# Kernel tuning notes

Hardware: AMD Instinct MI355X
Metric: run time of the kernel (lower is better)

Reference implementation:

```python
"""Hybrid bidirectional encoder layer (Hymba-style parallel head groups) applied to two request batches with shared weights.

Inputs:  x_prompt (BATCH, SEQ, D_MODEL), x_sample (DEC_BATCH, DEC_SEQ, D_MODEL), per-layer weights stacked on a leading DEPTH axis.
Outputs: (y_prompt (BATCH, SEQ, D_MODEL), y_sample (DEC_BATCH, DEC_SEQ, D_MODEL)).

Per layer:
  h = RMSNorm(x); one combined input projection -> [q_A | k_A | v_A | q_B | k_B | v_B]
  mixer A: LongNet mixture of dilated sliding-window attentions, (window, dilation) in (128,1),(512,4),(2048,16),
           keys at offsets +-d, +-2d, ... up to window/2 on each side plus self, taken by stride; the three results are
           merged with weights proportional to their softmax denominators. QK-norm, ALiBi on true distance.
  mixer B: banded grouped-query attention, |t-s| <= 128, learned per-head sink logit, QK-norm, ALiBi.
  each mixer output is RMS-normalised, concatenated and passed through one output projection; residual add.
  channel mixer: RMSNorm -> up-projection (gate|value) -> centred depthwise conv (width 3) -> SiLU(gate)*value -> down; residual add.
"""
import jax, jax.numpy as jnp
from jax import lax
import numpy as np

D_MODEL = 1024
BATCH = 1
SEQ = 16384
DEPTH = 1
DEC_BATCH = 16
DEC_SEQ = 2048

HEAD_DIM = 64
N_HEADS_A = 8
N_HEADS_B = 8
N_KV_B = 2
WIDTH_A = N_HEADS_A * HEAD_DIM
WIDTH_B = N_HEADS_B * HEAD_DIM
KV_WIDTH_B = N_KV_B * HEAD_DIM
MIX_WIDTH = WIDTH_A + WIDTH_B
IN_WIDTH = 3 * WIDTH_A + WIDTH_B + 2 * KV_WIDTH_B
DILATED_CONFIGS = ((128, 1), (512, 4), (2048, 16))
WINDOW_B = 128
D_FF = 2816
CONV_WIDTH = 3
EPS = 1e-6
NEG_INF = -1e30


def alibi_slopes():
    n = N_HEADS_A + N_HEADS_B
    h = np.arange(1, n + 1, dtype=np.float32)
    s = np.exp2(-8.0 * h / n).astype(np.float32)
    return jnp.asarray(s[N_HEADS_B:]), jnp.asarray(s[:N_HEADS_B])


def rms_norm(x, g):
    xf = x.astype(jnp.float32)
    y = xf * lax.rsqrt(jnp.mean(xf * xf, axis=-1, keepdims=True) + EPS)
    return (y * g.astype(jnp.float32)).astype(x.dtype)


def banded_attention(q, k, v, key_valid, radius, dist_scale, slopes, sink=None):
    """Bidirectional banded attention with |offset| <= radius, computed in blocks of size radius.
    q: (N, L, G, R, dh); k, v: (N, L, G, dh); key_valid: (N, L) bool; slopes: (G, R);
    dist_scale converts offsets to true token distance for ALiBi; sink: (G, R) or None.
    Returns out (N, L, G, R, dh) float32 and log-denominator lse (N, L, G, R) float32."""
    n, L, G, R, dh = q.shape
    blk = radius
    nb = -(-L // blk)
    pad = nb * blk - L
    q = jnp.pad(q, ((0, 0), (0, pad), (0, 0), (0, 0), (0, 0)))
    kv_pad = ((0, 0), (blk, pad + blk), (0, 0), (0, 0))
    k = jnp.pad(k, kv_pad)
    v = jnp.pad(v, kv_pad)
    valid = jnp.pad(key_valid, ((0, 0), (blk, pad + blk)))

    def windows(a):
        a = a.reshape((n, nb + 2, blk) + a.shape[2:])
        return jnp.concatenate([a[:, :-2], a[:, 1:-1], a[:, 2:]], axis=2)

    kw, vw, mw = windows(k), windows(v), windows(valid)
    qb = q.reshape(n, nb, blk, G, R, dh)
    s = jnp.einsum('nbqgrd,nbkgd->nbgrqk', qb, kw).astype(jnp.float32) * (dh ** -0.5)
    rel = jnp.arange(3 * blk)[None, :] - blk - jnp.arange(blk)[:, None]
    dist = jnp.abs(rel).astype(jnp.float32) * dist_scale
    s = s - slopes.astype(jnp.float32)[:, :, None, None] * dist
    allowed = (jnp.abs(rel) <= radius)[None, None, None, None] & mw[:, :, None, None, None, :]
    s = jnp.where(allowed, s, NEG_INF)
    m = jnp.max(s, axis=-1)
    if sink is not None:
        sk = sink.astype(jnp.float32)[None, None, :, :, None]
        m = jnp.maximum(m, sk)
    p = jnp.exp(s - m[..., None])
    denom = jnp.sum(p, axis=-1)
    if sink is not None:
        denom = denom + jnp.exp(sk - m)
    o = jnp.einsum('nbgrqk,nbkgd->nbqgrd', p.astype(v.dtype), vw).astype(jnp.float32)
    denom_t = jnp.transpose(denom, (0, 1, 4, 2, 3))
    m_t = jnp.transpose(m, (0, 1, 4, 2, 3))
    o = o / denom_t[..., None]
    lse = m_t + jnp.log(denom_t)
    o = o.reshape(n, nb * blk, G, R, dh)[:, :L]
    lse = lse.reshape(n, nb * blk, G, R)[:, :L]
    return o, lse


def dilated_attention(q, k, v, slopes):
    """Mixture of dilated sliding windows. q, k, v: (B, S, H, dh); slopes: (H,). Returns (B, S, H, dh) float32."""
    b, S, H, dh = q.shape
    outs, lses = [], []
    for window, d in DILATED_CONFIGS:
        radius = window // (2 * d)
        Sd = -(-S // d) * d
        pad = ((0, 0), (0, Sd - S), (0, 0), (0, 0))

        def split(a):
            a = a.reshape((b, Sd // d, d) + a.shape[2:])
            a = jnp.swapaxes(a, 1, 2)
            return a.reshape((b * d, Sd // d) + a.shape[3:])

        def merge(a):
            a = a.reshape((b, d, Sd // d) + a.shape[2:])
            a = jnp.swapaxes(a, 1, 2)
            return a.reshape((b, Sd) + a.shape[3:])[:, :S]

        valid = jnp.broadcast_to(jnp.arange(Sd) < S, (b, Sd))
        qs = split(jnp.pad(q, pad))[:, :, :, None]
        ks = split(jnp.pad(k, pad))
        vs = split(jnp.pad(v, pad))
        o, lse = banded_attention(qs, ks, vs, split(valid), radius, float(d), slopes[:, None])
        outs.append(merge(o[:, :, :, 0]))
        lses.append(merge(lse[:, :, :, 0]))
    w = jax.nn.softmax(jnp.stack(lses, axis=0), axis=0)
    return jnp.sum(w[..., None] * jnp.stack(outs, axis=0), axis=0)


def encoder_layer(x, norm1, w_in, q_norm_a, k_norm_a, q_norm_b, k_norm_b, sink_b,
                  out_norm_a, out_norm_b, w_out, norm2, w_up, conv_w, conv_b, w_down):
    b, S, _ = x.shape
    slopes_a, slopes_b = alibi_slopes()
    h = rms_norm(x, norm1)
    proj = h @ w_in
    cuts = [WIDTH_A, 2 * WIDTH_A, 3 * WIDTH_A, 3 * WIDTH_A + WIDTH_B, 3 * WIDTH_A + WIDTH_B + KV_WIDTH_B]
    qa, ka, va, qb, kb, vb = jnp.split(proj, cuts, axis=-1)

    qa = rms_norm(qa.reshape(b, S, N_HEADS_A, HEAD_DIM), q_norm_a)
    ka = rms_norm(ka.reshape(b, S, N_HEADS_A, HEAD_DIM), k_norm_a)
    va = va.reshape(b, S, N_HEADS_A, HEAD_DIM)
    ya = dilated_attention(qa, ka, va, slopes_a).astype(x.dtype).reshape(b, S, WIDTH_A)

    rep = N_HEADS_B // N_KV_B
    qb = rms_norm(qb.reshape(b, S, N_KV_B, rep, HEAD_DIM), q_norm_b)
    kb = rms_norm(kb.reshape(b, S, N_KV_B, HEAD_DIM), k_norm_b)
    vb = vb.reshape(b, S, N_KV_B, HEAD_DIM)
    valid = jnp.ones((b, S), dtype=bool)
    yb, _ = banded_attention(qb, kb, vb, valid, WINDOW_B, 1.0,
                             slopes_b.reshape(N_KV_B, rep), sink_b.reshape(N_KV_B, rep))
    yb = yb.astype(x.dtype).reshape(b, S, WIDTH_B)

    y = jnp.concatenate([rms_norm(ya, out_norm_a), rms_norm(yb, out_norm_b)], axis=-1)
    x = x + y @ w_out

    u = rms_norm(x, norm2) @ w_up
    half = CONV_WIDTH // 2
    up = jnp.pad(u, ((0, 0), (half, half), (0, 0)))
    c = conv_b
    for j in range(CONV_WIDTH):
        c = c + up[:, j:j + S] * conv_w[j]
    gate, val = jnp.split(c, 2, axis=-1)
    return x + (jax.nn.silu(gate) * val) @ w_down


def setup_inputs(seed: int = 0) -> dict:
    key = jax.random.key(seed)
    ks = jax.random.split(key, 20)
    f32 = jnp.float32

    def nrm(k, shape, scale):
        return jax.random.normal(k, shape, f32) * scale

    def gain(k, shape):
        return 1.0 + 0.02 * jax.random.normal(k, shape, f32)

    return {
        'x_prompt': nrm(ks[0], (BATCH, SEQ, D_MODEL), 1.0),
        'x_sample': nrm(ks[1], (DEC_BATCH, DEC_SEQ, D_MODEL), 1.0),
        'norm1': gain(ks[2], (DEPTH, D_MODEL)),
        'w_in': nrm(ks[3], (DEPTH, D_MODEL, IN_WIDTH), D_MODEL ** -0.5),
        'q_norm_a': gain(ks[4], (DEPTH, HEAD_DIM)),
        'k_norm_a': gain(ks[5], (DEPTH, HEAD_DIM)),
        'q_norm_b': gain(ks[6], (DEPTH, HEAD_DIM)),
        'k_norm_b': gain(ks[7], (DEPTH, HEAD_DIM)),
        'sink_b': nrm(ks[8], (DEPTH, N_HEADS_B), 0.1),
        'out_norm_a': gain(ks[9], (DEPTH, WIDTH_A)),
        'out_norm_b': gain(ks[10], (DEPTH, WIDTH_B)),
        'w_out': nrm(ks[11], (DEPTH, MIX_WIDTH, D_MODEL), MIX_WIDTH ** -0.5),
        'norm2': gain(ks[12], (DEPTH, D_MODEL)),
        'w_up': nrm(ks[13], (DEPTH, D_MODEL, 2 * D_FF), D_MODEL ** -0.5),
        'conv_w': nrm(ks[14], (DEPTH, CONV_WIDTH, 2 * D_FF), CONV_WIDTH ** -0.5),
        'conv_b': nrm(ks[15], (DEPTH, 2 * D_FF), 0.02),
        'w_down': nrm(ks[16], (DEPTH, D_FF, D_MODEL), D_FF ** -0.5),
    }


def reference(x_prompt, x_sample, norm1, w_in, q_norm_a, k_norm_a, q_norm_b, k_norm_b, sink_b,
              out_norm_a, out_norm_b, w_out, norm2, w_up, conv_w, conv_b, w_down):
    y_prompt = x_prompt
    y_sample = x_sample
    for l in range(DEPTH):
        layer_args = (norm1[l], w_in[l], q_norm_a[l], k_norm_a[l], q_norm_b[l], k_norm_b[l], sink_b[l],
                      out_norm_a[l], out_norm_b[l], w_out[l], norm2[l], w_up[l], conv_w[l], conv_b[l], w_down[l])
        y_prompt = encoder_layer(y_prompt, *layer_args)
        y_sample = encoder_layer(y_sample, *layer_args)
    return (y_prompt, y_sample)
```

## Files before the change

kernel.hip:

```cpp
#include <hip/hip_runtime.h>
#include <hip/hip_cooperative_groups.h>
#include <cstdio>
#include <cstdint>
namespace cg = cooperative_groups;
namespace pg8 {
#define PG8_LAS __attribute__((address_space(3)))
typedef unsigned short bf16_t;
typedef short bf16x8 __attribute__((ext_vector_type(8)));
typedef float f32x4 __attribute__((ext_vector_type(4)));
typedef unsigned u32x4 __attribute__((ext_vector_type(4)));
constexpr int BM = 256, BK = 64, HALF = 128, HTB = HALF * BK * 2  , STAGE_BYTES = 8 * HTB, NXCD = 8, WGM = 8;

__host__ __device__ __forceinline__ int lds_byte(int r, int c) { const int st = (r >> 4) * 2 + (c >> 5), rr = r & 15, cc = c & 31, ob = rr * 64 + cc * 2; return st * 1024 + (ob ^ (((ob >> 9) & 1) << 5)); }
__host__ __device__ __forceinline__ void stage_rc(int b, int& R, int& C) { const int st = b / 1024, sb = b % 1024, swz = sb ^ (((sb >> 9) & 1) << 5); R = (st >> 1) * 16 + swz / 64; C = (st & 1) * 32 + (swz % 64) / 2; }
__host__ __device__ __forceinline__ int perm32(int rho) { const int n = rho >> 4, i = rho & 15; return 8 * (i >> 2) + 4 * n + (i & 3); }

struct Unit { int pm, pn; };
struct Gemm { const bf16_t* A; const bf16_t* Bt; int M, N, K; int a_tile_rows; };

struct StaticOrder {
    int nM, nN, nwg, G, c;
    __host__ __device__ void init(int M, int N, int G_, int c_) { nM = M / BM; nN = N / BM; nwg = nM * nN; G = G_; c = c_; }
    __host__ __device__ bool next(int i, Unit& u) const {
        const long L = (long)i * G + c; if (L >= nwg) return false;
// ... 1 lines not shown
        const int nig = WGM * nN, gid = wgid / nig, fm = gid * WGM, gsz = (nM - fm) < WGM ? (nM - fm) : WGM;
        u.pm = fm + ((wgid % nig) % gsz); u.pn = (wgid % nig) / gsz; return true;
    }
    __device__ __forceinline__ void a_ready(const Unit&) const {}
    __device__ __forceinline__ void done(const Unit&) const {}
};

__device__ __forceinline__ unsigned cvt_pk_bf16(float lo, float hi) { unsigned r; asm volatile("v_cvt_pk_bf16_f32 %0, %1, %2" : "=v"(r) : "v"(lo), "v"(hi)); return r; }
typedef float f32x2 __attribute__((ext_vector_type(2))); typedef __bf16 bf16x2_t __attribute__((ext_vector_type(2)));
__device__ __forceinline__ unsigned cvtpk(float lo, float hi) { f32x2 v = {lo, hi}; bf16x2_t b = __builtin_convertvector(v, bf16x2_t); return __builtin_bit_cast(unsigned, b); }
constexpr int MTOK = 49152, MPROMPT = 16384, DMODEL = 1024, DFF_ = 2816;
__device__ __forceinline__ u32x4 pack8(const f32x4 a, const f32x4 b) { u32x4 w; w.x = cvtpk(a[0], a[1]); w.y = cvtpk(a[2], a[3]); w.z = cvtpk(b[0], b[1]); w.w = cvtpk(b[2], b[3]); return w; }

struct EpiProj {
    static constexpr bool PERM = true, AFTER_DRAIN = false;
    bf16_t* O; const float* gqa; const float* gka; const float* gqb; const float* gkb;
    __device__ __forceinline__ void operator()(f32x4 (&acc)[2][2][4][2], const Unit& u, int wr, int wc, int fr, int fq, int wid, int lane) const {
        const int hs = 4 * u.pn + wc;
        const float* g = nullptr; float sc = 1.f;
        if (hs < 8) { g = gqa; sc = 0.125f * 1.4426950408889634f; } else if (hs < 16) g = gka; else if (hs >= 24 && hs < 32) { g = gqb; sc = 0.125f * 1.4426950408889634f; } else if (hs >= 32 && hs < 34) g = gkb;
        const int row0 = u.pm * BM + wr * 64 + fr;
        bf16_t* obase = O + (size_t)row0 * 2304 + 64 * hs + 8 * fq;
        if (g) {
            f32x4 gg[2][2];
#pragma unroll
            for (int bj = 0; bj < 2; ++bj)
#pragma unroll
                for (int n = 0; n < 2; ++n) gg[bj][n] = *(const f32x4*)(g + 32 * bj + 8 * fq + 4 * n) * sc;
#pragma unroll
            for (int ai = 0; ai < 2; ++ai)
#pragma unroll
                for (int m = 0; m < 4; ++m) { float ss = 0.f;
#pragma unroll
                    for (int bj = 0; bj < 2; ++bj)
#pragma unroll
                        for (int n = 0; n < 2; ++n) { const f32x4 a = acc[ai][bj][m][n]; ss += (a[0] * a[0] + a[1] * a[1]) + (a[2] * a[2] + a[3] * a[3]); }
                    ss += __shfl_xor(ss, 16); ss += __shfl_xor(ss, 32);
                    const float rs = __builtin_amdgcn_rsqf(ss * (1.0f / 64.0f) + 1e-6f);
                    bf16_t* rowp = obase + (size_t)(ai * HALF + m * 16) * 2304;
#pragma unroll
                    for (int bj = 0; bj < 2; ++bj) *(u32x4*)(rowp + 32 * bj) = pack8(acc[ai][bj][m][0] * rs * gg[bj][0], acc[ai][bj][m][1] * rs * gg[bj][1]); }
        } else {
#pragma unroll
            for (int ai = 0; ai < 2; ++ai)
#pragma unroll
                for (int m = 0; m < 4; ++m) { bf16_t* rowp = obase + (size_t)(ai * HALF + m * 16) * 2304;
#pragma unroll
                    for (int bj = 0; bj < 2; ++bj) *(u32x4*)(rowp + 32 * bj) = pack8(acc[ai][bj][m][0], acc[ai][bj][m][1]); }
        }
    }
};
struct EpiOut {
    static constexpr bool PERM = true, AFTER_DRAIN = false;
    const float* xp; const float* xs; bf16_t* xb; float* ssq;
    __device__ __forceinline__ void operator()(f32x4 (&acc)[2][2][4][2], const Unit& u, int wr, int wc, int fr, int fq, int wid, int lane) const {
        const int col0 = u.pn * BM + wc * 32 + 8 * fq;
#pragma unroll
        for (int ai = 0; ai < 2; ++ai) {
            f32x4 xv[4][2][2];
#pragma unroll
            for (int m = 0; m < 4; ++m) { const int gr = u.pm * BM + ai * HALF + wr * 64 + m * 16 + fr;
                const float* xr = (gr < MPROMPT ? xp + (size_t)gr * DMODEL : xs + (size_t)(gr - MPROMPT) * DMODEL) + col0;
#pragma unroll
                for (int bj = 0; bj < 2; ++bj) { xv[m][bj][0] = *(const f32x4*)(xr + bj * HALF); xv[m][bj][1] = *(const f32x4*)(xr + bj * HALF + 4); } }
#pragma unroll
            for (int m = 0; m < 4; ++m) { const int gr = u.pm * BM + ai * HALF + wr * 64 + m * 16 + fr;
                float s = 0.f;
#pragma unroll
                for (int bj = 0; bj < 2; ++bj) { const f32x4 a = xv[m][bj][0] + acc[ai][bj][m][0], b = xv[m][bj][1] + acc[ai][bj][m][1];
                    s += (a[0] * a[0] + a[1] * a[1]) + (a[2] * a[2] + a[3] * a[3]) + (b[0] * b[0] + b[1] * b[1]) + (b[2] * b[2] + b[3] * b[3]);
                    *(u32x4*)(xb + (size_t)gr * DMODEL + col0 + bj * HALF) = pack8(a, b); }
                s += __shfl_xor(s, 16); s += __shfl_xor(s, 32);
                if (fq == 0) unsafeAtomicAdd(ssq + gr, s); }
            asm volatile("" ::: "memory");
        }
    }
};
struct EpiDown {
    static constexpr bool PERM = true, AFTER_DRAIN = false;
    const bf16_t* xb; float* out;
    __device__ __forceinline__ void operator()(f32x4 (&acc)[2][2][4][2], const Unit& u, int wr, int wc, int fr, int fq, int wid, int lane) const {
        const int col0 = u.pn * BM + wc * 32 + 8 * fq; const int gr0 = u.pm * BM + wr * 64 + fr;
        u32x4 w[2][4][2];
#pragma unroll
        for (int ai = 0; ai < 2; ++ai)
#pragma unroll
            for (int m = 0; m < 4; ++m)
#pragma unroll
                for (int bj = 0; bj < 2; ++bj) w[ai][m][bj] = *(const u32x4*)(xb + (size_t)(gr0 + ai * HALF + m * 16) * DMODEL + col0 + bj * HALF);
#pragma unroll
// ... 203 lines not shown
#ifndef PG8_SP2
#define PG8_SP2 true
#endif
#ifndef PG8_ALIGN
#define PG8_ALIGN true
#endif

constexpr int NWAVES = 8;
constexpr int DM = 1024, M = 49152, MP = 16384, INW = 2304, DFF = 2816, UPW = 5632;
constexpr int QA_OFF = 0, KA_OFF = 512, VA_OFF = 1024, QB_OFF = 1536, KB_OFF = 2048, VB_OFF = 2176;
constexpr int UP_TILES_M = 194;
constexpr float EPS = 1e-6f, LOG2E = 1.4426950408889634f;

constexpr size_t MiB = 1u << 20;
constexpr size_t WS_SSQ = 0;
constexpr size_t WS_BAR = 1 * MiB;
constexpr size_t WS_WIN = 2 * MiB, WS_WOUT = 7 * MiB, WS_WUP = 9 * MiB, WS_WDN = 20 * MiB;
constexpr size_t WS_XN = 32 * MiB;
constexpr size_t WS_PROJ = 130 * MiB;
constexpr size_t WS_OA = 346 * MiB;
constexpr size_t WS_H = 226 * MiB;
constexpr size_t WS_LA = 490 * MiB;
constexpr size_t WS_END = 496 * MiB;
static_assert(WS_XN + (size_t)(M + 256) * DM * 2 <= WS_PROJ && WS_PROJ + (size_t)M * INW * 2 <= WS_OA && WS_OA + 3 * (size_t)M * 512 * 2 <= WS_LA && WS_H + (size_t)M * DFF * 2 <= WS_LA && WS_PROJ + (size_t)M * DM * 2 <= WS_H, "d_ws map");

constexpr int RING_BYTES = 131072, XCH_OFF = RING_BYTES, MISC_OFF = XCH_OFF + 8192, LDS_BYTES = 147456;

#define LAS __attribute__((address_space(3)))
typedef unsigned short bf16;
typedef unsigned v4u __attribute__((ext_vector_type(4)));
// ... 89 lines not shown
__device__ __forceinline__ void p0_transpose_item(const float* W, int K, int N, bf16* WT, const float* kgain, LAS float* scr, int item, int lane) {
    const int nblk = N / 32, kb = item / nblk, nb = item % nblk, k0 = 64 * kb, n0 = 32 * nb;
#pragma unroll 8
    for (int i = 0; i < 32; ++i) { const int kk = 2 * i + (lane >> 5); float v = W[(size_t)(k0 + kk) * N + n0 + (lane & 31)]; if (kgain) v *= kgain[k0 + kk]; scr[kk * 33 + (lane & 31)] = v; }
    asm volatile("s_waitcnt lgkmcnt(0)" ::: "memory");
    const int c = lane & 7;
    int r0 = n0;
    if (MAP == 2) { const int hs = n0 >> 6; r0 = 256 * (hs >> 2) + 128 * ((n0 >> 5) & 1) + 32 * (hs & 3); }
    if (MAP == 1) r0 = n0 < DFF ? ((n0 >> 7) * 256 + (n0 & 127)) : ((((n0 - DFF) >> 7) * 256) + 128 + ((n0 - DFF) & 127));
#pragma unroll
    for (int j = 0; j < 4; ++j) { const int n = (lane >> 3) + 8 * j; const LAS float* s = scr + (8 * c) * 33 + n;
        v4u o; o.x = cvtpk(s[0 * 33], s[1 * 33]); o.y = cvtpk(s[2 * 33], s[3 * 33]); o.z = cvtpk(s[4 * 33], s[5 * 33]); o.w = cvtpk(s[6 * 33], s[7 * 33]);
        *(v4u*)(WT + (size_t)(r0 + n) * K + k0 + 8 * c) = o; }
    asm volatile("s_waitcnt lgkmcnt(0)" ::: "memory");
}
__device__ __forceinline__ void rms_rows4_to_bf16(const float* xrow, const float* g, bf16* orow, int lane) {
    f32x4 v[4][4]; float s[4];
#pragma unroll
    for (int k = 0; k < 4; ++k)
#pragma unroll
        for (int j = 0; j < 4; ++j) v[k][j] = ((const f32x4*)(xrow + (size_t)k * DM) + lane)[64 * j];
    f32x4 gg[4];
#pragma unroll
    for (int j = 0; j < 4; ++j) gg[j] = ((const f32x4*)g + lane)[64 * j];
#pragma unroll
    for (int k = 0; k < 4; ++k) { s[k] = 0.f;
#pragma unroll
        for (int j = 0; j < 4; ++j) s[k] += (v[k][j].x * v[k][j].x + v[k][j].y * v[k][j].y) + (v[k][j].z * v[k][j].z + v[k][j].w * v[k][j].w); }
#pragma unroll
    for (int o = 1; o < 64; o <<= 1) {
#pragma unroll
        for (int k = 0; k < 4; ++k) s[k] += __shfl_xor(s[k], o); }
#pragma unroll
    for (int k = 0; k < 4; ++k) { const float rstd = __builtin_amdgcn_rsqf(s[k] * (1.f / DM) + EPS);
        unsigned long long* o8 = (unsigned long long*)(orow + (size_t)k * DM) + lane;
#pragma unroll
        for (int j = 0; j < 4; ++j) o8[64 * j] = (unsigned long long)cvtpk(v[k][j].x * rstd * gg[j].x, v[k][j].y * rstd * gg[j].y) | ((unsigned long long)cvtpk(v[k][j].z * rstd * gg[j].z, v[k][j].w * rstd * gg[j].w) << 32); }
}

template <int NKEYS, int NTHR>
__device__ __forceinline__ void stage_load(v4u (&kr)[NKEYS * 8 / NTHR], v4u (&vr)[NKEYS * 8 / NTHR], const bf16* proj, int kcol, int vcol, int tok0, int dshift, int kidx0, int Ls, int t) {
    constexpr int NIT = NKEYS * 8 / NTHR;
    const int c = t & 7;
#pragma unroll
    for (int it = 0; it < NIT; ++it) { const int rho = (it * NTHR + t) >> 3, kidx = kidx0 + rho; const bool ok = (unsigned)kidx < (unsigned)Ls;
        const bf16* rowp = proj + (size_t)(tok0 + ((ok ? kidx : 0) << dshift)) * INW + 8 * c;
        kr[it] = *(const v4u*)(rowp + kcol); vr[it] = *(const v4u*)(rowp + vcol); }
}
template <int NKEYS, int NTHR>
__device__ __forceinline__ void stage_write(const v4u (&kr)[NKEYS * 8 / NTHR], const v4u (&vr)[NKEYS * 8 / NTHR], LAS unsigned char* Kl, LAS unsigned char* Vl, int t) {
    constexpr int NIT = NKEYS * 8 / NTHR;
    const int c = t & 7;
#pragma unroll
    for (int it = 0; it < NIT; ++it) { const int rho = (it * NTHR + t) >> 3;
        *(LAS v4u*)(Kl + rho * 128 + 16 * (c ^ ((rho >> 1) & 7))) = kr[it];
        *(LAS v4u*)(Vl + (c >> 2) * (NKEYS * 64) + rho * 64 + (c & 3) * 16) = vr[it]; }
}
__device__ __forceinline__ void load_q_raw(v4u (&raw)[4], const bf16* qrow, int lane) {
#pragma unroll
    for (int d0 = 0; d0 < 4; ++d0) raw[d0] = *(const v4u*)(qrow + 16 * d0 + 8 * (lane >> 5));
}
typedef short v4i16_t __attribute__((ext_vector_type(4)));
// ... 40 lines not shown
    const float nslope = -slope2;
#define LOADK(dst, jj) do { dst[0] = *(const LAS bf16x8*)(kp0 + (jj) * 4096); dst[1] = *(const LAS bf16x8*)(kp1 + (jj) * 4096); dst[2] = *(const LAS bf16x8*)(kp2 + (jj) * 4096); dst[3] = *(const LAS bf16x8*)(kp3 + (jj) * 4096); } while (0)
    bf16x8 kf[4];
    LOADK(kf, 0);
    attn_tile<R, true, EDGE, SAFE>(kf, va0, vhs, 0, kidx_t0, Ls, qf, base, nslope, negM, o, l, hi);
#pragma unroll 1
    for (int j = 1; j < NT - 1; ++j) {
        LOADK(kf, j);
        attn_tile<R, false, EDGE, SAFE>(kf, va0 + j * 2048, vhs, j, kidx_t0, Ls, qf, base, nslope, negM, o, l, hi);
    }
    LOADK(kf, NT - 1);
    attn_tile<R, true, EDGE, SAFE>(kf, va0 + (NT - 1) * 2048, vhs, NT - 1, kidx_t0, Ls, qf, base, nslope, negM, o, l, hi);
#undef LOADK
}
__device__ __forceinline__ void store_partial(const f32x16 (&o)[2], float l, bf16* OBuf, float* LB, int tokq0, int dshift, int h, int lane) {
    const int hi = lane >> 5, q = lane & 31; const size_t tok = (size_t)(tokq0 + (q << dshift));
    l += __shfl_xor(l, 32);
    if (hi == 0) LB[tok * 8 + h] = l;
    bf16* p = OBuf + tok * 512 + h * 64 + 4 * hi;
#pragma unroll
    for (int dh = 0; dh < 2; ++dh)
#pragma unroll
        for (int g = 0; g < 4; ++g) { unsigned long long w = (unsigned long long)cvtpk(o[dh][4 * g], o[dh][4 * g + 1]) | ((unsigned long long)cvtpk(o[dh][4 * g + 2], o[dh][4 * g + 3]) << 32);
            *(unsigned long long*)(p + 32 * dh + 8 * g) = w; }
}
struct AUnit { int tok0, dshift, Ls, cc, h, c; };
__device__ __forceinline__ AUnit decode_a(int su) {
    AUnit a; const int sidx = su / 48, k = su % 48, blk = sidx >> 3; a.h = sidx & 7; a.c = 2 - (k >> 4); a.dshift = 2 * a.c; const int kk = k & 15;
    int seq0, S, bis; if (blk < 8) { seq0 = 0; S = 16384; bis = blk; } else { seq0 = MP + 2048 * (blk - 8); S = 2048; bis = 0; }
    a.Ls = S >> a.dshift; const int lcpb = 4 - a.dshift  , res = kk >> lcpb; a.cc = (bis << lcpb) + (kk & ((1 << lcpb) - 1)); a.tok0 = seq0 + res; return a;
}
struct BUnit { int seq0, S, lcb, g2; };
__device__ __forceinline__ BUnit decode_b(int u) {
    BUnit b; b.g2 = u / 768; const int cb = u % 768;
// ... 8 lines not shown
#define qna (args.in[4])
#define kna (args.in[5])
#define qnb (args.in[6])
#define knb (args.in[7])
#define sinkb (args.in[8])
#define ona (args.in[9])
#define onb (args.in[10])
#define w_out (args.in[11])
#define norm2 (args.in[12])
#define w_up (args.in[13])
#define conv_w (args.in[14])
#define conv_b (args.in[15])
#define w_down (args.in[16])
#define out (args.dout)
#define SSQ ((float*)(args.ws + WS_SSQ))
#define WIN ((bf16*)(args.ws + WS_WIN))
#define WOUT ((bf16*)(args.ws + WS_WOUT))
#define WUP ((bf16*)(args.ws + WS_WUP))
#define WDN ((bf16*)(args.ws + WS_WDN))
#define XN ((bf16*)(args.ws + WS_XN) + DM)
#define PROJ ((bf16*)(args.ws + WS_PROJ))
#define Y ((bf16*)(args.ws + WS_PROJ))
#define OA ((bf16*)(args.ws + WS_OA))
#define OB ((bf16*)(args.ws + WS_XN) + DM)
#define HB ((bf16*)(args.ws + WS_H))
#define LA ((float*)(args.ws + WS_LA))
#define LBp ((float*)(args.ws + WS_LA) + 3 * (size_t)M * 8)
struct Args { const float* in[17]; float* dout; unsigned char* ws; };
__global__ void __launch_bounds__(NWAVES * 64, 2) fwd_megakernel(Args args) {
    extern __shared__ __attribute__((aligned(16))) unsigned char lds_raw[];
    cg::grid_group grid = cg::this_grid();
    LAS unsigned char* lds = (LAS unsigned char*)lds_raw;
    const int tid = threadIdx.x, lane = tid & 63, wave = __builtin_amdgcn_readfirstlane(tid >> 6);
    const int G = gridDim.x, bx = blockIdx.x;
    if (tid < 2) ((LAS unsigned*)(lds + MISC_OFF))[tid] = 0u;
    const int gw = bx * NWAVES + wave, NGW = G * NWAVES;
    __syncthreads();
    XcdBarrier bar = xcd_barrier_post((unsigned*)(args.ws + WS_BAR), (volatile LAS unsigned*)(lds + MISC_OFF));
    if (args.ws == nullptr) grid.sync();

    {
        LAS float* scr = (LAS float*)(lds + wave * 16384);
        constexpr int I_IN = (DM / 64) * (INW / 32), I_OUT = (DM / 64) * (DM / 32), I_UP = (DM / 64) * (UPW / 32), I_DN = (DFF / 64) * (DM / 32);
        for (int it = gw; it < I_IN + I_OUT + I_UP + I_DN; it += NGW) {
            int r = it;
            if (r < I_IN) { p0_transpose_item<2>(w_in, DM, INW, WIN, nullptr, scr, r, lane); continue; } r -= I_IN;
            if (r < I_OUT) { p0_transpose_item<0>(w_out, DM, DM, WOUT, nullptr, scr, r, lane); continue; } r -= I_OUT;
            if (r < I_UP) { p0_transpose_item<1>(w_up, DM, UPW, WUP, norm2, scr, r, lane); continue; } r -= I_UP;
            p0_transpose_item<0>(w_down, DFF, DM, WDN, nullptr, scr, r, lane);
        }
        for (int m = gw * 4; m < M; m += NGW * 4) rms_rows4_to_bf16(m < MP ? xp + (size_t)m * DM : xs + (size_t)(m - MP) * DM, norm1, XN + (size_t)m * DM, lane);
        for (int i = bx * 512 + tid; i < M; i += G * 512) SSQ[i] = 0.f;
    }
    xcd_barrier(bar);

    {
        pg8::Gemm g{XN, WIN, M, INW, DM, 256}; pg8::StaticOrder S; S.init(M, INW, G, bx);
        pg8::EpiProj E{PROJ, qna, kna, qnb, knb};
        pg8::gemm_phase<pg8::EpiProj, pg8::StaticOrder, PG8_ALIGN, PG8_SP2>(lds, g, S, E);
    }
    xcd_barrier(bar);

    {
        const float gqa = fabsf(qna[lane]), gka = fabsf(kna[lane]);
        const float boundA = __builtin_bit_cast(float, __builtin_amdgcn_readfirstlane(__builtin_bit_cast(int, 8.0f * wave_max(gqa) * wave_max(gka) * LOG2E)));
        const float negMa = boundA > 40.f ? -boundA : 0.f;
        {
            const int half = wave >> 2, w4 = wave & 3, th = tid & 255;
            LAS unsigned char* Kl = lds + half * 65536; LAS unsigned char* Vl = Kl + 32768;
            const int ubase = (G == 256) ? (bx & 7) * 576 + (bx >> 3) : bx, ustep = (G == 256) ? 32 : G, uend = (G == 256) ? (bx & 7) * 576 + 576 : 4608;
            v4u kr[8], vr[8], qraw[4]; AUnit nx = decode_a(2 * ubase + half);
            if (ubase < uend) { stage_load<256, 256>(kr, vr, PROJ, KA_OFF + nx.h * 64, VA_OFF + nx.h * 64, nx.tok0, nx.dshift, 128 * nx.cc - 64, nx.Ls, th);
                load_q_raw(qraw, PROJ + (size_t)(nx.tok0 + ((128 * nx.cc + 32 * w4 + (lane & 31)) << nx.dshift)) * INW + QA_OFF + nx.h * 64, lane); }
            for (int u = ubase; u < uend; u += ustep) {
                const AUnit a = nx;
                LDS_BAR();
                stage_write<256, 256>(kr, vr, Kl, Vl, th);
                bf16x8 qf[4];
#pragma unroll
                for (int d0 = 0; d0 < 4; ++d0) qf[d0] = __builtin_bit_cast(bf16x8, qraw[d0]);
                LDS_BAR();
                if (u + ustep < uend) { nx = decode_a(2 * (u + ustep) + half);
                    stage_load<256, 256>(kr, vr, PROJ, KA_OFF + nx.h * 64, VA_OFF + nx.h * 64, nx.tok0, nx.dshift, 128 * nx.cc - 64, nx.Ls, th);
                    load_q_raw(qraw, PROJ + (size_t)(nx.tok0 + ((128 * nx.cc + 32 * w4 + (lane & 31)) << nx.dshift)) * INW + QA_OFF + nx.h * 64, lane); }
                const int iq0 = 128 * a.cc + 32 * w4;
                f32x16 o[2]; float l = 0.f;
#pragma unroll
                for (int r = 0; r < 16; ++r) { o[0][r] = 0.f; o[1][r] = 0.f; }
                const float slope2 = __builtin_amdgcn_exp2f(-0.5f * (float)(a.h + 9) + (float)a.dshift) * LOG2E;
                const bool edge = iq0 - 64 < 0 || iq0 + 96 > a.Ls;
                if (__builtin_expect(negMa != 0.f, 0)) { if (edge) attn_task<5, 64, true, true>(Kl, Vl, 256 * 64, 32 * w4, iq0 - 64, a.Ls, qf, slope2, negMa, o, l, lane); else attn_task<5, 64, false, true>(Kl, Vl, 256 * 64, 32 * w4, iq0 - 64, a.Ls, qf, slope2, negMa, o, l, lane); }
                else if (edge) attn_task<5, 64, true, false>(Kl, Vl, 256 * 64, 32 * w4, iq0 - 64, a.Ls, qf, slope2, 0.f, o, l, lane);
                else attn_task<5, 64, false, false>(Kl, Vl, 256 * 64, 32 * w4, iq0 - 64, a.Ls, qf, slope2, 0.f, o, l, lane);
                asm volatile("s_nop 15\n\ts_nop 7" ::: "memory");
                store_partial(o, l, OA + (size_t)a.c * M * 512, LA + (size_t)a.c * M * 8, a.tok0 + (iq0 << a.dshift), a.dshift, a.h, lane);
            }
        }
        const float gqb = fabsf(qnb[lane]), gkb = fabsf(knb[lane]);
        const float boundB = __builtin_bit_cast(float, __builtin_amdgcn_readfirstlane(__builtin_bit_cast(int, 8.0f * wave_max(gqb) * wave_max(gkb) * LOG2E)));
        const float negMb = boundB > 40.f ? -boundB : 0.f;
        {
            LAS unsigned char* Kb = lds; LAS unsigned char* Vb = lds + 40960;
            const int ubase = (G == 256) ? (bx & 7) * 192 + (bx >> 3) : bx, ustep = (G == 256) ? 32 : G, uend = (G == 256) ? (bx & 7) * 192 + 192 : 1536;
            v4u kr[5], vr[5], qraw[4]; BUnit nx = decode_b(ubase);
            if (ubase < uend) { stage_load<320, 512>(kr, vr, PROJ, KB_OFF + nx.g2 * 64, VB_OFF + nx.g2 * 64, nx.seq0, 0, 64 * nx.lcb - 128, nx.S, tid);
                load_q_raw(qraw, PROJ + (size_t)(nx.seq0 + 64 * nx.lcb + 32 * (wave & 1) + (lane & 31)) * INW + QB_OFF + (4 * nx.g2 + (wave >> 1)) * 64, lane); }
            for (int u = ubase; u < uend; u += ustep) {
                const BUnit b = nx;
                LDS_BAR();
                stage_write<320, 512>(kr, vr, Kb, Vb, tid);
                bf16x8 qf[4];
#pragma unroll
                for (int d0 = 0; d0 < 4; ++d0) qf[d0] = __builtin_bit_cast(bf16x8, qraw[d0]);
                LDS_BAR();
                if (u + ustep < uend) { nx = decode_b(u + ustep);
                    stage_load<320, 512>(kr, vr, PROJ, KB_OFF + nx.g2 * 64, VB_OFF + nx.g2 * 64, nx.seq0, 0, 64 * nx.lcb - 128, nx.S, tid);
                    load_q_raw(qraw, PROJ + (size_t)(nx.seq0 + 64 * nx.lcb + 32 * (wave & 1) + (lane & 31)) * INW + QB_OFF + (4 * nx.g2 + (wave >> 1)) * 64, lane); }
                const int hb = 4 * b.g2 + (wave >> 1), iq0 = 64 * b.lcb + 32 * (wave & 1);
                f32x16 o[2]; float l = 0.f;
#pragma unroll
                for (int r = 0; r < 16; ++r) { o[0][r] = 0.f; o[1][r] = 0.f; }
                const float slope2 = __builtin_amdgcn_exp2f(-0.5f * (float)(hb + 1)) * LOG2E;
                const bool edge = iq0 - 128 < 0 || iq0 + 160 > b.S;
                if (__builtin_expect(negMb != 0.f, 0)) { if (edge) attn_task<9, 128, true, true>(Kb, Vb, 320 * 64, 32 * (wave & 1), iq0 - 128, b.S, qf, slope2, negMb, o, l, lane); else attn_task<9, 128, false, true>(Kb, Vb, 320 * 64, 32 * (wave & 1), iq0 - 128, b.S, qf, slope2, negMb, o, l, lane); }
                else if (edge) attn_task<9, 128, true, false>(Kb, Vb, 320 * 64, 32 * (wave & 1), iq0 - 128, b.S, qf, slope2, 0.f, o, l, lane);
                else attn_task<9, 128, false, false>(Kb, Vb, 320 * 64, 32 * (wave & 1), iq0 - 128, b.S, qf, slope2, 0.f, o, l, lane);
                asm volatile("s_nop 15\n\ts_nop 7" ::: "memory");
                store_partial(o, l, OB, LBp, b.seq0 + iq0, 0, hb, lane);
            }
        }
        xcd_barrier(bar);
        {
            const int hh = lane >> 3;
            const float sinkterm = __builtin_amdgcn_exp2f(sinkb[hh] * LOG2E + negMb);
            const f32x4 ga0 = *(const f32x4*)(ona + 8 * lane), ga1 = *(const f32x4*)(ona + 8 * lane + 4), gb0 = *(const f32x4*)(onb + 8 * lane), gb1 = *(const f32x4*)(onb + 8 * lane + 4);
            for (int m0 = gw * 4; m0 < M; m0 += NGW * 4) {
                v4u wa[4][3], wb[4]; float la[4], lb[4];
#pragma unroll
                for (int k = 0; k < 4; ++k) { const int m = m0 + k; la[k] = 0.f;
#pragma unroll
                    for (int c = 0; c < 3; ++c) { wa[k][c] = *(const v4u*)(OA + ((size_t)c * M + m) * 512 + 8 * lane); la[k] += LA[((size_t)c * M + m) * 8 + hh]; }
                    wb[k] = *(const v4u*)(OB + (size_t)m * 512 + 8 * lane); lb[k] = LBp[(size_t)m * 8 + hh] + sinkterm; }
                float ya[4][8], yb[4][8], sa[4], sb[4];
#pragma unroll
                for (int k = 0; k < 4; ++k) { const float ia = 1.0f / la[k], ib = 1.0f / lb[k];
                    ya[k][0] = (bf_lo(wa[k][0].x) + bf_lo(wa[k][1].x) + bf_lo(wa[k][2].x)) * ia; ya[k][1] = (bf_hi(wa[k][0].x) + bf_hi(wa[k][1].x) + bf_hi(wa[k][2].x)) * ia;
                    ya[k][2] = (bf_lo(wa[k][0].y) + bf_lo(wa[k][1].y) + bf_lo(wa[k][2].y)) * ia; ya[k][3] = (bf_hi(wa[k][0].y) + bf_hi(wa[k][1].y) + bf_hi(wa[k][2].y)) * ia;
                    ya[k][4] = (bf_lo(wa[k][0].z) + bf_lo(wa[k][1].z) + bf_lo(wa[k][2].z)) * ia; ya[k][5] = (bf_hi(wa[k][0].z) + bf_hi(wa[k][1].z) + bf_hi(wa[k][2].z)) * ia;
                    ya[k][6] = (bf_lo(wa[k][0].w) + bf_lo(wa[k][1].w) + bf_lo(wa[k][2].w)) * ia; ya[k][7] = (bf_hi(wa[k][0].w) + bf_hi(wa[k][1].w) + bf_hi(wa[k][2].w)) * ia;
                    yb[k][0] = bf_lo(wb[k].x) * ib; yb[k][1] = bf_hi(wb[k].x) * ib; yb[k][2] = bf_lo(wb[k].y) * ib; yb[k][3] = bf_hi(wb[k].y) * ib;
                    yb[k][4] = bf_lo(wb[k].z) * ib; yb[k][5] = bf_hi(wb[k].z) * ib; yb[k][6] = bf_lo(wb[k].w) * ib; yb[k][7] = bf_hi(wb[k].w) * ib;
                    sa[k] = 0.f; sb[k] = 0.f;
#pragma unroll
                    for (int i = 0; i < 8; ++i) { sa[k] += ya[k][i] * ya[k][i]; sb[k] += yb[k][i] * yb[k][i]; } }
#pragma unroll
                for (int o = 1; o < 64; o <<= 1) {
#pragma unroll
                    for (int k = 0; k < 4; ++k) { sa[k] += __shfl_xor(sa[k], o); sb[k] += __shfl_xor(sb[k], o); } }
#pragma unroll
                for (int k = 0; k < 4; ++k) { const int m = m0 + k;
                    const float ra = __builtin_amdgcn_rsqf(sa[k] * (1.f / 512.f) + EPS), rb = __builtin_amdgcn_rsqf(sb[k] * (1.f / 512.f) + EPS);
                    v4u oa, ob;
                    oa.x = cvtpk(ya[k][0] * ra * ga0.x, ya[k][1] * ra * ga0.y); oa.y = cvtpk(ya[k][2] * ra * ga0.z, ya[k][3] * ra * ga0.w); oa.z = cvtpk(ya[k][4] * ra * ga1.x, ya[k][5] * ra * ga1.y); oa.w = cvtpk(ya[k][6] * ra * ga1.z, ya[k][7] * ra * ga1.w);
                    ob.x = cvtpk(yb[k][0] * rb * gb0.x, yb[k][1] * rb * gb0.y); ob.y = cvtpk(yb[k][2] * rb * gb0.z, yb[k][3] * rb * gb0.w); ob.z = cvtpk(yb[k][4] * rb * gb1.x, yb[k][5] * rb * gb1.y); ob.w = cvtpk(yb[k][6] * rb * gb1.z, yb[k][7] * rb * gb1.w);
                    *(v4u*)(Y + (size_t)m * DM + 8 * lane) = oa; *(v4u*)(Y + (size_t)m * DM + 512 + 8 * lane) = ob; }
            }
        }
    }
    xcd_barrier(bar);

    {
        pg8::Gemm g{Y, WOUT, M, DM, DM, 256}; pg8::StaticOrder S; S.init(M, DM, G, bx);
        pg8::EpiOut E{xp, xs, XN, SSQ};
        pg8::gemm_phase<pg8::EpiOut, pg8::StaticOrder, PG8_ALIGN, PG8_SP2>(lds, g, S, E);
    }
    xcd_barrier(bar);

    {
        pg8::Gemm g{XN - DM, WUP, UP_TILES_M * 256, UPW, DM, 254}; pg8::StaticOrder S; S.init(UP_TILES_M * 256, UPW, G, bx);
        pg8::EpiUp E{HB, SSQ, conv_w, conv_b, (LAS float*)(lds + XCH_OFF)};
        pg8::gemm_phase<pg8::EpiUp, pg8::StaticOrder, true, PG8_SP2>(lds, g, S, E);
    }
    xcd_barrier(bar);

    {
        pg8::Gemm g{HB, WDN, M, DM, DFF, 256}; pg8::StaticOrder S; S.init(M, DM, G, bx);
        pg8::EpiDown E{XN, out};
        pg8::gemm_phase<pg8::EpiDown, pg8::StaticOrder, PG8_ALIGN, PG8_SP2>(lds, g, S, E);
// ... 28 lines not shown
```

Measured before the change: 1.550 ms.

## Store projections head-major, defer RMSNorm scale to epilogue, reuse bf16 residual

The input projection output is now written in a head-major layout (head, token, 64), so attention K/V/Q staging reads contiguous 128-byte rows instead of strided rows of the 2304-wide buffer. The first RMSNorm is split: the prep pass writes raw bf16 x plus per-row sum of squares, norm1 is folded into the transposed W_in, and the rstd is applied in the projection epilogue. The output-projection epilogue adds its residual from the bf16 copy instead of re-reading fp32 inputs, and the mixer-B partial output buffer moves into the output buffer. This cuts memory traffic but rounds the residual to bf16 before the add, and it relies on the workspace aliasing staying valid.

```diff
diff --git a/kernel.hip b/kernel.hip
--- a/kernel.hip
+++ b/kernel.hip
@@ -39,13 +39,21 @@
 
 struct EpiProj {
     static constexpr bool PERM = true, AFTER_DRAIN = false;
-    bf16_t* O; const float* gqa; const float* gka; const float* gqb; const float* gkb;
+    bf16_t* O; const float* ssq1; const float* gqa; const float* gka; const float* gqb; const float* gkb;
     __device__ __forceinline__ void operator()(f32x4 (&acc)[2][2][4][2], const Unit& u, int wr, int wc, int fr, int fq, int wid, int lane) const {
         const int hs = 4 * u.pn + wc;
         const float* g = nullptr; float sc = 1.f;
         if (hs < 8) { g = gqa; sc = 0.125f * 1.4426950408889634f; } else if (hs < 16) g = gka; else if (hs >= 24 && hs < 32) { g = gqb; sc = 0.125f * 1.4426950408889634f; } else if (hs >= 32 && hs < 34) g = gkb;
         const int row0 = u.pm * BM + wr * 64 + fr;
-        bf16_t* obase = O + (size_t)row0 * 2304 + 64 * hs + 8 * fq;
+        bf16_t* obase = O + ((size_t)hs * MTOK + row0) * 64 + 8 * fq;
+#pragma unroll
+        for (int ai = 0; ai < 2; ++ai)
+#pragma unroll
+            for (int m = 0; m < 4; ++m) { const float r1 = __builtin_amdgcn_rsqf(ssq1[row0 + ai * HALF + m * 16] * (1.0f / DMODEL) + 1e-6f);
+#pragma unroll
+                for (int bj = 0; bj < 2; ++bj)
+#pragma unroll
+                    for (int n = 0; n < 2; ++n) acc[ai][bj][m][n] *= r1; }
         if (g) {
             f32x4 gg[2][2];
 #pragma unroll
@@ -62,14 +70,14 @@
                         for (int n = 0; n < 2; ++n) { const f32x4 a = acc[ai][bj][m][n]; ss += (a[0] * a[0] + a[1] * a[1]) + (a[2] * a[2] + a[3] * a[3]); }
                     ss += __shfl_xor(ss, 16); ss += __shfl_xor(ss, 32);
                     const float rs = __builtin_amdgcn_rsqf(ss * (1.0f / 64.0f) + 1e-6f);
-                    bf16_t* rowp = obase + (size_t)(ai * HALF + m * 16) * 2304;
+                    bf16_t* rowp = obase + (size_t)(ai * HALF + m * 16) * 64;
 #pragma unroll
                     for (int bj = 0; bj < 2; ++bj) *(u32x4*)(rowp + 32 * bj) = pack8(acc[ai][bj][m][0] * rs * gg[bj][0], acc[ai][bj][m][1] * rs * gg[bj][1]); }
         } else {
 #pragma unroll
             for (int ai = 0; ai < 2; ++ai)
 #pragma unroll
-                for (int m = 0; m < 4; ++m) { bf16_t* rowp = obase + (size_t)(ai * HALF + m * 16) * 2304;
+                for (int m = 0; m < 4; ++m) { bf16_t* rowp = obase + (size_t)(ai * HALF + m * 16) * 64;
 #pragma unroll
                     for (int bj = 0; bj < 2; ++bj) *(u32x4*)(rowp + 32 * bj) = pack8(acc[ai][bj][m][0], acc[ai][bj][m][1]); }
         }
@@ -77,28 +85,30 @@
 };
 struct EpiOut {
     static constexpr bool PERM = true, AFTER_DRAIN = false;
-    const float* xp; const float* xs; bf16_t* xb; float* ssq;
+    bf16_t* xb; float* ssq;
     __device__ __forceinline__ void operator()(f32x4 (&acc)[2][2][4][2], const Unit& u, int wr, int wc, int fr, int fq, int wid, int lane) const {
-        const int col0 = u.pn * BM + wc * 32 + 8 * fq;
-#pragma unroll
-        for (int ai = 0; ai < 2; ++ai) {
-            f32x4 xv[4][2][2];
-#pragma unroll
-            for (int m = 0; m < 4; ++m) { const int gr = u.pm * BM + ai * HALF + wr * 64 + m * 16 + fr;
-                const float* xr = (gr < MPROMPT ? xp + (size_t)gr * DMODEL : xs + (size_t)(gr - MPROMPT) * DMODEL) + col0;
-#pragma unroll
-                for (int bj = 0; bj < 2; ++bj) { xv[m][bj][0] = *(const f32x4*)(xr + bj * HALF); xv[m][bj][1] = *(const f32x4*)(xr + bj * HALF + 4); } }
-#pragma unroll
-            for (int m = 0; m < 4; ++m) { const int gr = u.pm * BM + ai * HALF + wr * 64 + m * 16 + fr;
+        const int col0 = u.pn * BM + wc * 32 + 8 * fq; const int gr0 = u.pm * BM + wr * 64 + fr;
+        u32x4 w[2][4][2];
+#pragma unroll
+        for (int ai = 0; ai < 2; ++ai)
+#pragma unroll
+            for (int m = 0; m < 4; ++m)
+#pragma unroll
+                for (int bj = 0; bj < 2; ++bj) w[ai][m][bj] = *(const u32x4*)(xb + (size_t)(gr0 + ai * HALF + m * 16) * DMODEL + col0 + bj * HALF);
+#pragma unroll
+        for (int ai = 0; ai < 2; ++ai)
+#pragma unroll
+            for (int m = 0; m < 4; ++m) { const int gr = gr0 + ai * HALF + m * 16;
                 float s = 0.f;
 #pragma unroll
-                for (int bj = 0; bj < 2; ++bj) { const f32x4 a = xv[m][bj][0] + acc[ai][bj][m][0], b = xv[m][bj][1] + acc[ai][bj][m][1];
+                for (int bj = 0; bj < 2; ++bj) { const u32x4 v = w[ai][m][bj];
+                    f32x4 a = {__uint_as_float(v.x << 16), __uint_as_float(v.x & 0xffff0000u), __uint_as_float(v.y << 16), __uint_as_float(v.y & 0xffff0000u)};
+                    f32x4 b = {__uint_as_float(v.z << 16), __uint_as_float(v.z & 0xffff0000u), __uint_as_float(v.w << 16), __uint_as_float(v.w & 0xffff0000u)};
+                    a += acc[ai][bj][m][0]; b += acc[ai][bj][m][1];
                     s += (a[0] * a[0] + a[1] * a[1]) + (a[2] * a[2] + a[3] * a[3]) + (b[0] * b[0] + b[1] * b[1]) + (b[2] * b[2] + b[3] * b[3]);
                     *(u32x4*)(xb + (size_t)gr * DMODEL + col0 + bj * HALF) = pack8(a, b); }
                 s += __shfl_xor(s, 16); s += __shfl_xor(s, 32);
                 if (fq == 0) unsafeAtomicAdd(ssq + gr, s); }
-            asm volatile("" ::: "memory");
-        }
     }
 };
 struct EpiDown {
@@ -332,6 +342,7 @@
 
 constexpr size_t MiB = 1u << 20;
 constexpr size_t WS_SSQ = 0;
+constexpr size_t WS_SSQ1 = 512 * 1024;
 constexpr size_t WS_BAR = 1 * MiB;
 constexpr size_t WS_WIN = 2 * MiB, WS_WOUT = 7 * MiB, WS_WUP = 9 * MiB, WS_WDN = 20 * MiB;
 constexpr size_t WS_XN = 32 * MiB;
@@ -451,38 +462,34 @@
         *(v4u*)(WT + (size_t)(r0 + n) * K + k0 + 8 * c) = o; }
     asm volatile("s_waitcnt lgkmcnt(0)" ::: "memory");
 }
-__device__ __forceinline__ void rms_rows4_to_bf16(const float* xrow, const float* g, bf16* orow, int lane) {
+__device__ __forceinline__ void rows4_to_bf16(const float* xrow, bf16* orow, float* ssq, int lane) {
     f32x4 v[4][4]; float s[4];
 #pragma unroll
     for (int k = 0; k < 4; ++k)
 #pragma unroll
         for (int j = 0; j < 4; ++j) v[k][j] = ((const f32x4*)(xrow + (size_t)k * DM) + lane)[64 * j];
-    f32x4 gg[4];
-#pragma unroll
-    for (int j = 0; j < 4; ++j) gg[j] = ((const f32x4*)g + lane)[64 * j];
 #pragma unroll
     for (int k = 0; k < 4; ++k) { s[k] = 0.f;
 #pragma unroll
-        for (int j = 0; j < 4; ++j) s[k] += (v[k][j].x * v[k][j].x + v[k][j].y * v[k][j].y) + (v[k][j].z * v[k][j].z + v[k][j].w * v[k][j].w); }
+        for (int j = 0; j < 4; ++j) s[k] += (v[k][j].x * v[k][j].x + v[k][j].y * v[k][j].y) + (v[k][j].z * v[k][j].z + v[k][j].w * v[k][j].w);
+        unsigned long long* o8 = (unsigned long long*)(orow + (size_t)k * DM) + lane;
+#pragma unroll
+        for (int j = 0; j < 4; ++j) o8[64 * j] = (unsigned long long)cvtpk(v[k][j].x, v[k][j].y) | ((unsigned long long)cvtpk(v[k][j].z, v[k][j].w) << 32); }
 #pragma unroll
     for (int o = 1; o < 64; o <<= 1) {
 #pragma unroll
         for (int k = 0; k < 4; ++k) s[k] += __shfl_xor(s[k], o); }
-#pragma unroll
-    for (int k = 0; k < 4; ++k) { const float rstd = __builtin_amdgcn_rsqf(s[k] * (1.f / DM) + EPS);
-        unsigned long long* o8 = (unsigned long long*)(orow + (size_t)k * DM) + lane;
-#pragma unroll
-        for (int j = 0; j < 4; ++j) o8[64 * j] = (unsigned long long)cvtpk(v[k][j].x * rstd * gg[j].x, v[k][j].y * rstd * gg[j].y) | ((unsigned long long)cvtpk(v[k][j].z * rstd * gg[j].z, v[k][j].w * rstd * gg[j].w) << 32); }
+    if (lane < 4) ssq[lane] = lane == 0 ? s[0] : lane == 1 ? s[1] : lane == 2 ? s[2] : s[3];
 }
 
 template <int NKEYS, int NTHR>
-__device__ __forceinline__ void stage_load(v4u (&kr)[NKEYS * 8 / NTHR], v4u (&vr)[NKEYS * 8 / NTHR], const bf16* proj, int kcol, int vcol, int tok0, int dshift, int kidx0, int Ls, int t) {
+__device__ __forceinline__ void stage_load(v4u (&kr)[NKEYS * 8 / NTHR], v4u (&vr)[NKEYS * 8 / NTHR], const bf16* kbase, const bf16* vbase, int tok0, int dshift, int kidx0, int Ls, int t) {
     constexpr int NIT = NKEYS * 8 / NTHR;
     const int c = t & 7;
 #pragma unroll
     for (int it = 0; it < NIT; ++it) { const int rho = (it * NTHR + t) >> 3, kidx = kidx0 + rho; const bool ok = (unsigned)kidx < (unsigned)Ls;
-        const bf16* rowp = proj + (size_t)(tok0 + ((ok ? kidx : 0) << dshift)) * INW + 8 * c;
-        kr[it] = *(const v4u*)(rowp + kcol); vr[it] = *(const v4u*)(rowp + vcol); }
+        const size_t off = (size_t)(tok0 + ((ok ? kidx : 0) << dshift)) * 64 + 8 * c;
+        kr[it] = *(const v4u*)(kbase + off); vr[it] = *(const v4u*)(vbase + off); }
 }
 template <int NKEYS, int NTHR>
 __device__ __forceinline__ void stage_write(const v4u (&kr)[NKEYS * 8 / NTHR], const v4u (&vr)[NKEYS * 8 / NTHR], LAS unsigned char* Kl, LAS unsigned char* Vl, int t) {
@@ -553,10 +560,10 @@
 #undef LOADK
 }
 __device__ __forceinline__ void store_partial(const f32x16 (&o)[2], float l, bf16* OBuf, float* LB, int tokq0, int dshift, int h, int lane) {
-    const int hi = lane >> 5, q = lane & 31; const size_t tok = (size_t)(tokq0 + (q << dshift));
+    const int hi = lane >> 5, q = lane & 31; const size_t row = (size_t)h * M + (size_t)(tokq0 + (q << dshift));
     l += __shfl_xor(l, 32);
-    if (hi == 0) LB[tok * 8 + h] = l;
-    bf16* p = OBuf + tok * 512 + h * 64 + 4 * hi;
+    if (hi == 0) LB[row] = l;
+    bf16* p = OBuf + row * 64 + 4 * hi;
 #pragma unroll
     for (int dh = 0; dh < 2; ++dh)
 #pragma unroll
@@ -595,6 +602,7 @@
 #define w_down (args.in[16])
 #define out (args.dout)
 #define SSQ ((float*)(args.ws + WS_SSQ))
+#define SSQ1 ((float*)(args.ws + WS_SSQ1))
 #define WIN ((bf16*)(args.ws + WS_WIN))
 #define WOUT ((bf16*)(args.ws + WS_WOUT))
 #define WUP ((bf16*)(args.ws + WS_WUP))
@@ -603,7 +611,7 @@
 #define PROJ ((bf16*)(args.ws + WS_PROJ))
 #define Y ((bf16*)(args.ws + WS_PROJ))
 #define OA ((bf16*)(args.ws + WS_OA))
-#define OB ((bf16*)(args.ws + WS_XN) + DM)
+#define OB ((bf16*)args.dout)
 #define HB ((bf16*)(args.ws + WS_H))
 #define LA ((float*)(args.ws + WS_LA))
 #define LBp ((float*)(args.ws + WS_LA) + 3 * (size_t)M * 8)
@@ -625,19 +633,19 @@
         constexpr int I_IN = (DM / 64) * (INW / 32), I_OUT = (DM / 64) * (DM / 32), I_UP = (DM / 64) * (UPW / 32), I_DN = (DFF / 64) * (DM / 32);
         for (int it = gw; it < I_IN + I_OUT + I_UP + I_DN; it += NGW) {
             int r = it;
-            if (r < I_IN) { p0_transpose_item<2>(w_in, DM, INW, WIN, nullptr, scr, r, lane); continue; } r -= I_IN;
+            if (r < I_IN) { p0_transpose_item<2>(w_in, DM, INW, WIN, norm1, scr, r, lane); continue; } r -= I_IN;
             if (r < I_OUT) { p0_transpose_item<0>(w_out, DM, DM, WOUT, nullptr, scr, r, lane); continue; } r -= I_OUT;
             if (r < I_UP) { p0_transpose_item<1>(w_up, DM, UPW, WUP, norm2, scr, r, lane); continue; } r -= I_UP;
             p0_transpose_item<0>(w_down, DFF, DM, WDN, nullptr, scr, r, lane);
         }
-        for (int m = gw * 4; m < M; m += NGW * 4) rms_rows4_to_bf16(m < MP ? xp + (size_t)m * DM : xs + (size_t)(m - MP) * DM, norm1, XN + (size_t)m * DM, lane);
+        for (int m = gw * 4; m < M; m += NGW * 4) rows4_to_bf16(m < MP ? xp + (size_t)m * DM : xs + (size_t)(m - MP) * DM, XN + (size_t)m * DM, SSQ1 + m, lane);
         for (int i = bx * 512 + tid; i < M; i += G * 512) SSQ[i] = 0.f;
     }
     xcd_barrier(bar);
 
     {
         pg8::Gemm g{XN, WIN, M, INW, DM, 256}; pg8::StaticOrder S; S.init(M, INW, G, bx);
-        pg8::EpiProj E{PROJ, qna, kna, qnb, knb};
+        pg8::EpiProj E{PROJ, SSQ1, qna, kna, qnb, knb};
         pg8::gemm_phase<pg8::EpiProj, pg8::StaticOrder, PG8_ALIGN, PG8_SP2>(lds, g, S, E);
     }
     xcd_barrier(bar);
@@ -651,8 +659,8 @@
             LAS unsigned char* Kl = lds + half * 65536; LAS unsigned char* Vl = Kl + 32768;
             const int ubase = (G == 256) ? (bx & 7) * 576 + (bx >> 3) : bx, ustep = (G == 256) ? 32 : G, uend = (G == 256) ? (bx & 7) * 576 + 576 : 4608;
             v4u kr[8], vr[8], qraw[4]; AUnit nx = decode_a(2 * ubase + half);
-            if (ubase < uend) { stage_load<256, 256>(kr, vr, PROJ, KA_OFF + nx.h * 64, VA_OFF + nx.h * 64, nx.tok0, nx.dshift, 128 * nx.cc - 64, nx.Ls, th);
-                load_q_raw(qraw, PROJ + (size_t)(nx.tok0 + ((128 * nx.cc + 32 * w4 + (lane & 31)) << nx.dshift)) * INW + QA_OFF + nx.h * 64, lane); }
+            if (ubase < uend) { stage_load<256, 256>(kr, vr, PROJ + (size_t)(8 + nx.h) * M * 64, PROJ + (size_t)(16 + nx.h) * M * 64, nx.tok0, nx.dshift, 128 * nx.cc - 64, nx.Ls, th);
+                load_q_raw(qraw, PROJ + ((size_t)nx.h * M + (nx.tok0 + ((128 * nx.cc + 32 * w4 + (lane & 31)) << nx.dshift))) * 64, lane); }
             for (int u = ubase; u < uend; u += ustep) {
                 const AUnit a = nx;
                 LDS_BAR();
@@ -662,8 +670,8 @@
                 for (int d0 = 0; d0 < 4; ++d0) qf[d0] = __builtin_bit_cast(bf16x8, qraw[d0]);
                 LDS_BAR();
                 if (u + ustep < uend) { nx = decode_a(2 * (u + ustep) + half);
-                    stage_load<256, 256>(kr, vr, PROJ, KA_OFF + nx.h * 64, VA_OFF + nx.h * 64, nx.tok0, nx.dshift, 128 * nx.cc - 64, nx.Ls, th);
-                    load_q_raw(qraw, PROJ + (size_t)(nx.tok0 + ((128 * nx.cc + 32 * w4 + (lane & 31)) << nx.dshift)) * INW + QA_OFF + nx.h * 64, lane); }
+                    stage_load<256, 256>(kr, vr, PROJ + (size_t)(8 + nx.h) * M * 64, PROJ + (size_t)(16 + nx.h) * M * 64, nx.tok0, nx.dshift, 128 * nx.cc - 64, nx.Ls, th);
+                    load_q_raw(qraw, PROJ + ((size_t)nx.h * M + (nx.tok0 + ((128 * nx.cc + 32 * w4 + (lane & 31)) << nx.dshift))) * 64, lane); }
                 const int iq0 = 128 * a.cc + 32 * w4;
                 f32x16 o[2]; float l = 0.f;
 #pragma unroll
@@ -684,8 +692,8 @@
             LAS unsigned char* Kb = lds; LAS unsigned char* Vb = lds + 40960;
             const int ubase = (G == 256) ? (bx & 7) * 192 + (bx >> 3) : bx, ustep = (G == 256) ? 32 : G, uend = (G == 256) ? (bx & 7) * 192 + 192 : 1536;
             v4u kr[5], vr[5], qraw[4]; BUnit nx = decode_b(ubase);
-            if (ubase < uend) { stage_load<320, 512>(kr, vr, PROJ, KB_OFF + nx.g2 * 64, VB_OFF + nx.g2 * 64, nx.seq0, 0, 64 * nx.lcb - 128, nx.S, tid);
-                load_q_raw(qraw, PROJ + (size_t)(nx.seq0 + 64 * nx.lcb + 32 * (wave & 1) + (lane & 31)) * INW + QB_OFF + (4 * nx.g2 + (wave >> 1)) * 64, lane); }
+            if (ubase < uend) { stage_load<320, 512>(kr, vr, PROJ + (size_t)(32 + nx.g2) * M * 64, PROJ + (size_t)(34 + nx.g2) * M * 64, nx.seq0, 0, 64 * nx.lcb - 128, nx.S, tid);
+                load_q_raw(qraw, PROJ + ((size_t)(24 + 4 * nx.g2 + (wave >> 1)) * M + (nx.seq0 + 64 * nx.lcb + 32 * (wave & 1) + (lane & 31))) * 64, lane); }
             for (int u = ubase; u < uend; u += ustep) {
                 const BUnit b = nx;
                 LDS_BAR();
@@ -695,8 +703,8 @@
                 for (int d0 = 0; d0 < 4; ++d0) qf[d0] = __builtin_bit_cast(bf16x8, qraw[d0]);
                 LDS_BAR();
                 if (u + ustep < uend) { nx = decode_b(u + ustep);
-                    stage_load<320, 512>(kr, vr, PROJ, KB_OFF + nx.g2 * 64, VB_OFF + nx.g2 * 64, nx.seq0, 0, 64 * nx.lcb - 128, nx.S, tid);
-                    load_q_raw(qraw, PROJ + (size_t)(nx.seq0 + 64 * nx.lcb + 32 * (wave & 1) + (lane & 31)) * INW + QB_OFF + (4 * nx.g2 + (wave >> 1)) * 64, lane); }
+                    stage_load<320, 512>(kr, vr, PROJ + (size_t)(32 + nx.g2) * M * 64, PROJ + (size_t)(34 + nx.g2) * M * 64, nx.seq0, 0, 64 * nx.lcb - 128, nx.S, tid);
+                    load_q_raw(qraw, PROJ + ((size_t)(24 + 4 * nx.g2 + (wave >> 1)) * M + (nx.seq0 + 64 * nx.lcb + 32 * (wave & 1) + (lane & 31))) * 64, lane); }
                 const int hb = 4 * b.g2 + (wave >> 1), iq0 = 64 * b.lcb + 32 * (wave & 1);
                 f32x16 o[2]; float l = 0.f;
 #pragma unroll
@@ -720,8 +728,8 @@
 #pragma unroll
                 for (int k = 0; k < 4; ++k) { const int m = m0 + k; la[k] = 0.f;
 #pragma unroll
-                    for (int c = 0; c < 3; ++c) { wa[k][c] = *(const v4u*)(OA + ((size_t)c * M + m) * 512 + 8 * lane); la[k] += LA[((size_t)c * M + m) * 8 + hh]; }
-                    wb[k] = *(const v4u*)(OB + (size_t)m * 512 + 8 * lane); lb[k] = LBp[(size_t)m * 8 + hh] + sinkterm; }
+                    for (int c = 0; c < 3; ++c) { wa[k][c] = *(const v4u*)(OA + (((size_t)c * 8 + hh) * M + m) * 64 + 8 * (lane & 7)); la[k] += LA[((size_t)c * 8 + hh) * M + m]; }
+                    wb[k] = *(const v4u*)(OB + ((size_t)hh * M + m) * 64 + 8 * (lane & 7)); lb[k] = LBp[(size_t)hh * M + m] + sinkterm; }
                 float ya[4][8], yb[4][8], sa[4], sb[4];
 #pragma unroll
                 for (int k = 0; k < 4; ++k) { const float ia = 1.0f / la[k], ib = 1.0f / lb[k];
@@ -752,7 +760,7 @@
 
     {
         pg8::Gemm g{Y, WOUT, M, DM, DM, 256}; pg8::StaticOrder S; S.init(M, DM, G, bx);
-        pg8::EpiOut E{xp, xs, XN, SSQ};
+        pg8::EpiOut E{XN, SSQ};
         pg8::gemm_phase<pg8::EpiOut, pg8::StaticOrder, PG8_ALIGN, PG8_SP2>(lds, g, S, E);
     }
     xcd_barrier(bar);
```

Result: no change. 1.537 ms (-0.8%).
